# Kernel optimization log

Hardware: AMD Instinct MI355X
Metric: run time of the kernel (lower is better)

## Reference

```python
"""One inference step of a 1-layer hybrid streaming encoder (Hymba-style parallel head groups).

Each layer: h = RMSNorm_pre(x); one combined input projection whose columns are partitioned into
  group A: forgetting attention (FoX), 8 heads x 64, q/k/v + per-head forget-gate logit + SiLU gate path (512)
  group B: differential attention, 4 heads, q/k halves 2x64, values 128, + SiLU gate path (512)
branch outputs (each multiplied by SiLU of its gate path) are concatenated (1024) -> one output projection
-> RMSNorm_post -> added to residual. FoX heads are per-frame causal with the cumulative log-forget bias;
diff heads are chunk-causal (CHUNK=64 block-causal mask) with a T5 relative-position bias table shared by all layers.

Inputs:
  x_prompt (BATCH, SEQ, D_MODEL), x_sample (DEC_BATCH, DEC_SEQ, D_MODEL)
  cache_fox_k, cache_fox_v  (DEPTH, DEC_BATCH, PAST_LEN, FOX_HEADS, FOX_HD)
  cache_fox_logf            (DEPTH, DEC_BATCH, PAST_LEN, FOX_HEADS)
  cache_diff_k              (DEPTH, DEC_BATCH, PAST_LEN, DIFF_HEADS, 2*DIFF_HD)   [k1 | k2]
  cache_diff_v              (DEPTH, DEC_BATCH, PAST_LEN, DIFF_HEADS, 2*DIFF_HD)
  weights (per layer, leading DEPTH axis) and rel_bias (NUM_BUCKETS, DIFF_HEADS) shared across layers.
Output tuple:
  (y_prompt (BATCH,SEQ,D), y_sample (DEC_BATCH,DEC_SEQ,D),
   fox_k_prompt, fox_v_prompt (DEPTH,BATCH,SEQ,FOX_HEADS,FOX_HD), fox_logf_prompt (DEPTH,BATCH,SEQ,FOX_HEADS),
   diff_k_prompt, diff_v_prompt (DEPTH,BATCH,SEQ,DIFF_HEADS,2*DIFF_HD),
   fox_k_sample, fox_v_sample (DEPTH,DEC_BATCH,DEC_SEQ,FOX_HEADS,FOX_HD), fox_logf_sample (DEPTH,DEC_BATCH,DEC_SEQ,FOX_HEADS),
   diff_k_sample, diff_v_sample (DEPTH,DEC_BATCH,DEC_SEQ,DIFF_HEADS,2*DIFF_HD))
"""
import math
import jax, jax.numpy as jnp
from jax import lax
import numpy as np

D_MODEL = 1024
BATCH = 1
SEQ = 16384
DEPTH = 1
DEC_BATCH = 32
DEC_SEQ = 64
PAST_LEN = 4096

CHUNK = 64
QBLOCK = 128
MIX_WIDTH = D_MODEL
FOX_HEADS = 8
FOX_HD = MIX_WIDTH // 2 // FOX_HEADS
FOX_W = FOX_HEADS * FOX_HD
DIFF_HEADS = 4
DIFF_HD = MIX_WIDTH // 2 // (2 * DIFF_HEADS)
DIFF_W = DIFF_HEADS * 2 * DIFF_HD
NUM_BUCKETS = 32
MAX_DISTANCE = 128
EPS = 1e-6
NEG_INF = -1e30
IN_SPLITS = (FOX_W, FOX_W, FOX_W, FOX_HEADS, FOX_W, DIFF_W, DIFF_W, DIFF_W, DIFF_W)
IN_COLS = sum(IN_SPLITS)
SPLIT_POINTS = [int(c) for c in np.cumsum(IN_SPLITS)[:-1]]


def rmsnorm(x, g):
    xf = x.astype(jnp.float32)
    y = xf * lax.rsqrt(jnp.mean(xf * xf, axis=-1, keepdims=True) + EPS)
    return (y * g.astype(jnp.float32)).astype(x.dtype)


def t5_bucket(rel):
    """T5 bidirectional bucket of rel = key_pos - query_pos (int32)."""
    half = NUM_BUCKETS // 2
    max_exact = half // 2
    ret = jnp.where(rel > 0, half, 0)
    n = jnp.abs(rel)
    nf = jnp.maximum(n, 1).astype(jnp.float32)
    large = max_exact + (jnp.log(nf / max_exact) / math.log(MAX_DISTANCE / max_exact)
                         * (half - max_exact)).astype(jnp.int32)
    large = jnp.minimum(large, half - 1)
    return ret + jnp.where(n < max_exact, n, large)


def _to_blocks(a, qb):
    b, sq = a.shape[:2]
    a = a.reshape((b, sq // qb, qb) + a.shape[2:])
    return jnp.moveaxis(a, 1, 0)


def _from_blocks(a):
    a = jnp.moveaxis(a, 0, 1)
    return a.reshape((a.shape[0], a.shape[1] * a.shape[2]) + a.shape[3:])


def fox_attention(q, k, v, cum_q, cum_k, q_pos, k_pos):
    """Forgetting attention. q (B,Sq,H,dh); k,v (B,Sk,H,dh); cum_* = cumulative log-forget (B,S,H) f32.
    logit[t,s] = q_t.k_s/sqrt(dh) + cum[t] - cum[s], mask s <= t (per-frame causal)."""
    qb = min(QBLOCK, q.shape[1])
    scale = FOX_HD ** -0.5
    cum_kT = jnp.swapaxes(cum_k, 1, 2)

    def block(args):
        qi, ci, pi = args
        s = jnp.einsum('bqhd,bkhd->bhqk', qi, k).astype(jnp.float32) * scale
        s = s + jnp.swapaxes(ci, 1, 2)[..., :, None] - cum_kT[..., None, :]
        s = jnp.where(k_pos[None, :] <= pi[:, None], s, NEG_INF)
        p = jax.nn.softmax(s, axis=-1).astype(v.dtype)
        return jnp.einsum('bhqk,bkhd->bqhd', p, v)

    out = lax.map(block, (_to_blocks(q, qb), _to_blocks(cum_q, qb), q_pos.reshape(-1, qb)))
    return _from_blocks(out)


def diff_attention(q1, q2, k1, k2, v, lam, rel_bias, q_pos, k_pos):
    """Differential attention: (softmax(q1k1+b) - lam*softmax(q2k2+b)) v, chunk-causal mask.
    q* (B,Sq,H,dh); k* (B,Sk,H,dh); v (B,Sk,H,2dh); rel_bias (NUM_BUCKETS,H)."""
    qb = min(QBLOCK, q1.shape[1])
    scale = DIFF_HD ** -0.5
    k_chunk = k_pos // CHUNK

    def block(args):
        q1i, q2i, pi = args
        bias = jnp.moveaxis(rel_bias[t5_bucket(k_pos[None, :] - pi[:, None])], -1, 0).astype(jnp.float32)
        mask = k_chunk[None, :] <= (pi // CHUNK)[:, None]

        def probs(qi, ki):
            s = jnp.einsum('bqhd,bkhd->bhqk', qi, ki).astype(jnp.float32) * scale + bias
            return jax.nn.softmax(jnp.where(mask, s, NEG_INF), axis=-1)

        p = probs(q1i, k1) - lam * probs(q2i, k2)
        return jnp.einsum('bhqk,bkhd->bqhd', p.astype(v.dtype), v)

    out = lax.map(block, (_to_blocks(q1, qb), _to_blocks(q2, qb), q_pos.reshape(-1, qb)))
    return _from_blocks(out)


def mixer_layer(x, past, g_pre, w_in, b_f, lq1, lk1, lq2, lk2, subln_g, w_out, g_post, rel_bias, layer_idx):
    """x (B,S,D); past = None or (fox_k, fox_v, fox_logf, diff_k, diff_v) cached rows of P earlier frames."""
    b, s, _ = x.shape
    h = rmsnorm(x, g_pre)
    proj = jnp.einsum('bsd,dc->bsc', h, w_in)
    fq, fk, fv, ff, fg, dq, dk, dv, dg = jnp.split(proj, SPLIT_POINTS, axis=-1)
    fq = fq.reshape(b, s, FOX_HEADS, FOX_HD)
    fk = fk.reshape(b, s, FOX_HEADS, FOX_HD)
    fv = fv.reshape(b, s, FOX_HEADS, FOX_HD)
    logf = jax.nn.log_sigmoid(ff.astype(jnp.float32) + b_f.astype(jnp.float32))
    dq = dq.reshape(b, s, DIFF_HEADS, 2 * DIFF_HD)
    dk = dk.reshape(b, s, DIFF_HEADS, 2 * DIFF_HD)
    dv = dv.reshape(b, s, DIFF_HEADS, 2 * DIFF_HD)
    new_rows = (fk, fv, logf.astype(x.dtype), dk, dv)

    if past is None:
        p_len = 0
        fk_all, fv_all, logf_all, dk_all, dv_all = fk, fv, logf, dk, dv
    else:
        pk, pv, plogf, pdk, pdv = past
        p_len = pk.shape[1]
        fk_all = jnp.concatenate([pk.astype(fk.dtype), fk], axis=1)
        fv_all = jnp.concatenate([pv.astype(fv.dtype), fv], axis=1)
        logf_all = jnp.concatenate([plogf.astype(jnp.float32), logf], axis=1)
        dk_all = jnp.concatenate([pdk.astype(dk.dtype), dk], axis=1)
        dv_all = jnp.concatenate([pdv.astype(dv.dtype), dv], axis=1)
    k_pos = jnp.arange(p_len + s, dtype=jnp.int32)
    q_pos = k_pos[p_len:]

    cum = jnp.cumsum(logf_all, axis=1)
    fox_o = fox_attention(fq, fk_all, fv_all, cum[:, p_len:], cum, q_pos, k_pos).reshape(b, s, FOX_W)

    lam_init = 0.8 - 0.6 * math.exp(-0.3 * layer_idx)
    lam = (jnp.exp(jnp.sum(lq1.astype(jnp.float32) * lk1.astype(jnp.float32)))
           - jnp.exp(jnp.sum(lq2.astype(jnp.float32) * lk2.astype(jnp.float32))) + lam_init)
    diff_o = diff_attention(dq[..., :DIFF_HD], dq[..., DIFF_HD:], dk_all[..., :DIFF_HD], dk_all[..., DIFF_HD:],
                            dv_all, lam, rel_bias, q_pos, k_pos)
    diff_o = (rmsnorm(diff_o, subln_g) * (1.0 - lam_init)).reshape(b, s, DIFF_W)

    mixed = jnp.concatenate([fox_o * jax.nn.silu(fg), diff_o * jax.nn.silu(dg)], axis=-1)
    out = jnp.einsum('bsc,cd->bsd', mixed, w_out)
    return x + rmsnorm(out, g_post), new_rows


def setup_inputs(seed: int = 0) -> dict:
    key = jax.random.key(seed)
    ks = jax.random.split(key, 20)
    f32 = jnp.float32
    cache_shape_f = (DEPTH, DEC_BATCH, PAST_LEN, FOX_HEADS, FOX_HD)
    cache_shape_d = (DEPTH, DEC_BATCH, PAST_LEN, DIFF_HEADS, 2 * DIFF_HD)
    return {
        "x_prompt": jax.random.normal(ks[0], (BATCH, SEQ, D_MODEL), f32),
        "x_sample": jax.random.normal(ks[1], (DEC_BATCH, DEC_SEQ, D_MODEL), f32),
        "cache_fox_k": jax.random.normal(ks[2], cache_shape_f, f32),
        "cache_fox_v": jax.random.normal(ks[3], cache_shape_f, f32),
        "cache_fox_logf": jax.nn.log_sigmoid(3.0 + jax.random.normal(ks[4], (DEPTH, DEC_BATCH, PAST_LEN, FOX_HEADS), f32)),
        "cache_diff_k": jax.random.normal(ks[5], cache_shape_d, f32),
        "cache_diff_v": jax.random.normal(ks[6], cache_shape_d, f32),
        "norm_pre_g": 1.0 + 0.02 * jax.random.normal(ks[7], (DEPTH, D_MODEL), f32),
        "w_in": jax.random.normal(ks[8], (DEPTH, D_MODEL, IN_COLS), f32) * D_MODEL ** -0.5,
        "forget_bias": 3.0 + 0.1 * jax.random.normal(ks[9], (DEPTH, FOX_HEADS), f32),
        "lambda_q1": 0.1 * jax.random.normal(ks[10], (DEPTH, DIFF_HD), f32),
        "lambda_k1": 0.1 * jax.random.normal(ks[11], (DEPTH, DIFF_HD), f32),
        "lambda_q2": 0.1 * jax.random.normal(ks[12], (DEPTH, DIFF_HD), f32),
        "lambda_k2": 0.1 * jax.random.normal(ks[13], (DEPTH, DIFF_HD), f32),
        "subln_g": 1.0 + 0.02 * jax.random.normal(ks[14], (DEPTH, 2 * DIFF_HD), f32),
        "w_out": jax.random.normal(ks[15], (DEPTH, MIX_WIDTH, D_MODEL), f32) * MIX_WIDTH ** -0.5,
        "norm_post_g": 1.0 + 0.02 * jax.random.normal(ks[16], (DEPTH, D_MODEL), f32),
        "rel_bias": 0.5 * jax.random.normal(ks[17], (NUM_BUCKETS, DIFF_HEADS), f32),
    }


def reference(x_prompt, x_sample, cache_fox_k, cache_fox_v, cache_fox_logf, cache_diff_k, cache_diff_v,
              norm_pre_g, w_in, forget_bias, lambda_q1, lambda_k1, lambda_q2, lambda_k2, subln_g, w_out,
              norm_post_g, rel_bias):
    y_p = x_prompt
    y_s = x_sample
    rows_p = []
    rows_s = []
    for l in range(DEPTH):
        params = (norm_pre_g[l], w_in[l], forget_bias[l], lambda_q1[l], lambda_k1[l], lambda_q2[l],
                  lambda_k2[l], subln_g[l], w_out[l], norm_post_g[l], rel_bias)
        y_p, new_p = mixer_layer(y_p, None, *params, l)
        past = (cache_fox_k[l], cache_fox_v[l], cache_fox_logf[l], cache_diff_k[l], cache_diff_v[l])
        y_s, new_s = mixer_layer(y_s, past, *params, l)
        rows_p.append(new_p)
        rows_s.append(new_s)
    fox_k_p = jnp.stack([r[0] for r in rows_p], axis=0)
    fox_v_p = jnp.stack([r[1] for r in rows_p], axis=0)
    fox_logf_p = jnp.stack([r[2] for r in rows_p], axis=0)
    diff_k_p = jnp.stack([r[3] for r in rows_p], axis=0)
    diff_v_p = jnp.stack([r[4] for r in rows_p], axis=0)
    fox_k_s = jnp.stack([r[0] for r in rows_s], axis=0)
    fox_v_s = jnp.stack([r[1] for r in rows_s], axis=0)
    fox_logf_s = jnp.stack([r[2] for r in rows_s], axis=0)
    diff_k_s = jnp.stack([r[3] for r in rows_s], axis=0)
    diff_v_s = jnp.stack([r[4] for r in rows_s], axis=0)
    return (y_p, y_s, fox_k_p, fox_v_p, fox_logf_p, diff_k_p, diff_v_p,
            fox_k_s, fox_v_s, fox_logf_s, diff_k_s, diff_v_s)
```

## Files before the change

### kernel.hip

```cpp
#include <hip/hip_runtime.h>
#include <cstdio>
#include <cstdint>
#define GAS __attribute__((address_space(1)))
#define LAS __attribute__((address_space(3)))
namespace pg8 {
#define PG8_LAS __attribute__((address_space(3)))
typedef unsigned short bf16_t;
typedef short bf16x8 __attribute__((ext_vector_type(8)));
typedef float f32x4 __attribute__((ext_vector_type(4)));
typedef unsigned u32x4 __attribute__((ext_vector_type(4)));
constexpr int BM = 256, BK = 64, HALF = 128, HTB = HALF * BK * 2  , STAGE_BYTES = 8 * HTB, NXCD = 8, WGM = 8;

__host__ __device__ __forceinline__ int lds_byte(int r, int c) { const int st = (r >> 4) * 2 + (c >> 5), rr = r & 15, cc = c & 31, ob = rr * 64 + cc * 2; return st * 1024 + (ob ^ (((ob >> 9) & 1) << 5)); }
__host__ __device__ __forceinline__ void stage_rc(int b, int& R, int& C) { const int st = b / 1024, sb = b % 1024, swz = sb ^ (((sb >> 9) & 1) << 5); R = (st >> 1) * 16 + swz / 64; C = (st & 1) * 32 + (swz % 64) / 2; }
__host__ __device__ __forceinline__ int perm32(int rho) { const int n = rho >> 4, i = rho & 15; return 8 * (i >> 2) + 4 * n + (i & 3); }

struct Unit { int pm, pn; };
struct Gemm { const bf16_t* A; const bf16_t* Bt; int M, N, K; };

struct StaticOrder {
    int nM, nN, nwg, G, c;
    __host__ __device__ void init(int M, int N, int G_, int c_) { nM = M / BM; nN = N / BM; nwg = nM * nN; G = G_; c = c_; }
    __host__ __device__ bool next(int i, Unit& u) const {
        const long L = (long)i * G + c; if (L >= nwg) return false;
// ... 236 lines not shown
__device__ __forceinline__ XcdBarrier xcd_barrier_post(unsigned* bar, volatile LAS unsigned* st) {
    XcdBarrier b; b.bar = bar; b.x = xb_xcc_id(); b.st = st;
    if (threadIdx.x == 0) (void)xb_add(&bar[XB_XCNT(b.x)], 1u);
    return b;
}
__device__ __forceinline__ void xcd_barrier_complete(unsigned* bar, unsigned x, unsigned& nloc, unsigned& nx) {
    const unsigned G = gridDim.x * gridDim.y * gridDim.z;
    unsigned sum, cnt, mine, sp = 0u;
    for (;;) {
        sum = 0u; cnt = 0u; mine = 0u;
#pragma unroll
        for (unsigned j = 0; j < 16; ++j) { const unsigned c = xb_ld(&bar[XB_XCNT(j)]); sum += c; cnt += (c > 0u) ? 1u : 0u; mine = (j == x) ? c : mine; }
        if (sum == G) break;
        __builtin_amdgcn_s_sleep(1);
        if ((++sp & 255u) == 0u) { if (xb_ld(&bar[XB_TMO])) break; if (sp > XB_SPIN_CAP) { atomicAdd(&bar[XB_TMO], 1u); break; } }
    }
    nloc = mine > 0u ? mine : 1u; nx = cnt > 0u ? cnt : 1u;
}

__device__ __forceinline__ void xcd_barrier(const XcdBarrier& b) {
    asm volatile("s_waitcnt vmcnt(0)" ::: "memory");
    __syncthreads();
    if (threadIdx.x == 0) {
        unsigned* bar = b.bar;
        __builtin_amdgcn_s_waitcnt(0);
        unsigned nloc = b.st[0], nx = b.st[1];
        if (nloc == 0u) { xcd_barrier_complete(bar, b.x, nloc, nx); b.st[0] = nloc; b.st[1] = nx; }
        const unsigned old = xb_add(&bar[XB_XSUB(b.x)], 1u);
        const unsigned gen = old / nloc;
        if (old + 1u == (gen + 1u) * nloc) {
            __builtin_amdgcn_fence(__ATOMIC_RELEASE, "agent");
            asm volatile("s_waitcnt vmcnt(0)" ::: "memory");
            const unsigned og = xb_add(&bar[XB_TOP], 1u);
            const unsigned tg = og / nx;
            if (og + 1u == (tg + 1u) * nx) xb_add(&bar[XB_TOPGEN], 1u);
            else XB_SPIN(xb_ld(&bar[XB_TOPGEN]) == tg, bar);
            __builtin_amdgcn_fence(__ATOMIC_ACQUIRE, "agent");
            xb_add(&bar[XB_XGEN(b.x)], 1u);
            asm volatile("s_waitcnt vmcnt(0)" ::: "memory");
        } else {
            XB_SPIN(xb_ld(&bar[XB_XGEN(b.x)]) == gen, bar);
            __builtin_amdgcn_fence(__ATOMIC_ACQUIRE, "agent");
            asm volatile("s_waitcnt vmcnt(0)" ::: "memory");
        }
    }
    __syncthreads();
}

constexpr int NWAVES = 8;
#ifndef LBW
#define LBW 2
#endif
constexpr int D = 1024, NP = 16384, NS = 2048, MT = NP + NS;
constexpr int PAST = 4096, NB = 32;
constexpr int WIN_LD = 4104;
constexpr float EPSN = 1e-6f;
constexpr float LOG2E = 1.4426950408889634f;
constexpr float C2 = 0.125f * LOG2E;
constexpr float NEGBIG = -1e30f;
constexpr float SKIP_THR = 48.0f;
constexpr float RESC_THR = 8.0f;
constexpr size_t O_FKP = 18874368, O_FVP = 27262976, O_LFP = 35651584, O_DKP = 35782656, O_DVP = 44171264, O_FKS = 52559872, O_FVS = 53608448, O_LFS = 54657024, O_DKS = 54673408, O_DVS = 55721984, O_TOTAL = 56770560;
constexpr size_t MiB = 1u << 20;
constexpr size_t WS_CTL = 0, CTL_ZERO_BYTES = 65536;
constexpr size_t WS_WTIN = 2 * MiB, WS_WTOUT = 10 * MiB, WS_LCUM = 12 * MiB, WS_TTOT = 13 * MiB, WS_LC = 14 * MiB, WS_TC = 18 * MiB, WS_SS = 19 * MiB;
constexpr size_t WS_H = 32 * MiB;
constexpr size_t WS_SEG = 68 * MiB, SEG_BYTES = 18 * MiB;
constexpr size_t WS_STASH = 316 * MiB;
constexpr size_t WS_OUTF = 244 * MiB;
constexpr size_t WS_END = 380 * MiB;
constexpr int CW_BAR = 4096;
constexpr int CW_Q0 = 64, CW_Q1 = 128, CW_Q2 = 192, CW_Q3 = 256;
constexpr int CW_FLAGS = 8192;
constexpr int CW_NRM = 512;
constexpr int RING_BYTES = 131072;
constexpr int MISC_OFF = RING_BYTES;
constexpr int LDS_BYTES = 147456;

typedef unsigned short bf16;
typedef unsigned v4u __attribute__((ext_vector_type(4)));
typedef float f32x4 __attribute__((ext_vector_type(4)));
typedef float f32x16 __attribute__((ext_vector_type(16)));
typedef short bf16x8 __attribute__((ext_vector_type(8)));
typedef short s16x4 __attribute__((ext_vector_type(4)));
typedef short v4i16_t __attribute__((ext_vector_type(4)));
#define LDS_WAIT() asm volatile("s_waitcnt lgkmcnt(0)" ::: "memory")

__device__ __forceinline__ unsigned f2bf(float f) { unsigned u = __builtin_bit_cast(unsigned, f); return (u + 0x7fffu + ((u >> 16) & 1u)) >> 16; }
typedef float f32x2_t __attribute__((ext_vector_type(2))); typedef __bf16 bf16x2_t __attribute__((ext_vector_type(2)));
__device__ __forceinline__ unsigned pk2(float lo, float hi) { f32x2_t v = {lo, hi}; bf16x2_t b = __builtin_convertvector(v, bf16x2_t); return __builtin_bit_cast(unsigned, b); }
__device__ __forceinline__ float bf2f(unsigned short b) { return __builtin_bit_cast(float, (unsigned)b << 16); }
__device__ __forceinline__ float wave_sum(float v) {
#pragma unroll
    for (int o = 1; o < 64; o <<= 1) v += __shfl_xor(v, o);
    return v;
}
__device__ __forceinline__ unsigned ldu(const unsigned* p) { return __hip_atomic_load(p, __ATOMIC_RELAXED, __HIP_MEMORY_SCOPE_AGENT); }
__device__ __forceinline__ int crow(int r, int hi) { return (r & 3) + 8 * (r >> 2) + 4 * hi; }

struct Args {
    const float* x_p; const float* x_s; const float* ck; const float* cv; const float* clf; const float* cdk; const float* cdv;
    const float* g_pre; const float* w_in; const float* b_f; const float* lq1; const float* lk1; const float* lq2; const float* lk2;
    const float* subln; const float* w_out; const float* g_post; const float* relb;
    float* out; unsigned char* ws;
};

__device__ __forceinline__ void p0_transpose_item(const float* W, int ldw, int K, int nblk, int split, int skip, bf16* WT, LAS float* scr, int item, int lane) {
    const int kb = item / nblk, nb = item % nblk, k0 = 64 * kb, n0 = 32 * nb, w0 = n0 + (n0 >= split ? skip : 0);
#pragma unroll 8
    for (int i = 0; i < 32; ++i) { const int kk = 2 * i + (lane >> 5); scr[kk * 33 + (lane & 31)] = W[(size_t)(k0 + kk) * ldw + w0 + (lane & 31)]; }
    LDS_WAIT(); asm volatile("" ::: "memory");
    const int c = lane & 7;
#pragma unroll
    for (int j = 0; j < 4; ++j) { const int n = (lane >> 3) + 8 * j; const LAS float* s = scr + (8 * c) * 33 + n;
        v4u o; o.x = pk2(s[0 * 33], s[1 * 33]); o.y = pk2(s[2 * 33], s[3 * 33]); o.z = pk2(s[4 * 33], s[5 * 33]); o.w = pk2(s[6 * 33], s[7 * 33]);
        *(v4u*)(WT + (size_t)(n0 + n) * K + k0 + 8 * c) = o; }
    LDS_WAIT(); asm volatile("" ::: "memory");
}

__device__ __forceinline__ void p0_prologue(const Args& A, LAS unsigned char* lds, int vcu, int G) {
    const int tid = threadIdx.x, lane = tid & 63, wave = __builtin_amdgcn_readfirstlane(tid >> 6);
    const int gw = vcu * NWAVES + wave, NGW = G * NWAVES;
    {
        LAS float* scr = (LAS float*)(lds + wave * 16384);
        bf16* WTin = (bf16*)(A.ws + WS_WTIN); bf16* WTout = (bf16*)(A.ws + WS_WTOUT);
        constexpr int I_IN = (D / 64) * (4096 / 32), I_OUT = (D / 64) * (D / 32);
        for (int it = gw; it < I_IN + I_OUT; it += NGW) {
            if (it < I_IN) p0_transpose_item(A.w_in, WIN_LD, D, 4096 / 32, 1536, 8, WTin, scr, it, lane);
            else p0_transpose_item(A.w_out, D, D, D / 32, 1 << 30, 0, WTout, scr, it - I_IN, lane);
        }
    }
    {
        float* LC = (float*)(A.ws + WS_LC); float* TC = (float*)(A.ws + WS_TC);
        for (int ch = gw; ch < NB * 64; ch += NGW) {
            const float* src = A.clf + (size_t)ch * 512 + lane * 8;
            f32x4 a = *(const f32x4*)src, b = *(const f32x4*)(src + 4);
            float v[8] = {a[0], a[1], a[2], a[3], b[0], b[1], b[2], b[3]};
#pragma unroll
            for (int o = 1; o < 64; o <<= 1) {
#pragma unroll
                for (int j = 0; j < 8; ++j) { const float t = __shfl_up(v[j], o); if (lane >= o) v[j] += t; }
            }
            float* dst = LC + (size_t)ch * 512 + lane * 8;
            *(f32x4*)dst = (f32x4){v[0], v[1], v[2], v[3]}; *(f32x4*)(dst + 4) = (f32x4){v[4], v[5], v[6], v[7]};
            if (lane == 63) { float* t = TC + (size_t)ch * 8; *(f32x4*)t = (f32x4){v[0], v[1], v[2], v[3]}; *(f32x4*)(t + 4) = (f32x4){v[4], v[5], v[6], v[7]}; }
        }
    }
    __syncthreads();
    {
        LAS float* wff = (LAS float*)lds;
        LAS float* lfb = (LAS float*)(lds + 32768);
        for (int i = tid; i < 1024 * 8; i += 512) wff[i] = A.w_in[(size_t)(i >> 3) * WIN_LD + 1536 + (i & 7)];
        __syncthreads();
        bf16* H = (bf16*)(A.ws + WS_H); float* LCUM = (float*)(A.ws + WS_LCUM); float* TTOT = (float*)(A.ws + WS_TTOT);
        f32x4 g[4];
#pragma unroll
        for (int j = 0; j < 4; ++j) g[j] = *(const f32x4*)(A.g_pre + 4 * lane + 256 * j);
        const float bfv = A.b_f[lane & 7];
        for (int blk = vcu; blk < MT / 64; blk += G) {
            for (int i = 0; i < 8; ++i) {
                const int rl = wave * 8 + i, row = blk * 64 + rl;
                const float* xr = (row < NP) ? (A.x_p + (size_t)row * D) : (A.x_s + (size_t)(row - NP) * D);
                f32x4 v[4]; float s = 0.f;
#pragma unroll
                for (int j = 0; j < 4; ++j) { v[j] = *(const f32x4*)(xr + 4 * lane + 256 * j); s += (v[j][0] * v[j][0] + v[j][1] * v[j][1]) + (v[j][2] * v[j][2] + v[j][3] * v[j][3]); }
                const float rstd = 1.0f / sqrtf(wave_sum(s) * (1.0f / D) + EPSN);
                float ff[8] = {0.f, 0.f, 0.f, 0.f, 0.f, 0.f, 0.f, 0.f};
                unsigned long long* o8 = (unsigned long long*)(H + (size_t)row * D) + lane;
#pragma unroll
                for (int j = 0; j < 4; ++j) {
                    const f32x4 hv = v[j] * rstd * g[j];
                    o8[64 * j] = (unsigned long long)pk2(hv[0], hv[1]) | ((unsigned long long)pk2(hv[2], hv[3]) << 32);
#pragma unroll
                    for (int e = 0; e < 4; ++e) { const LAS float* wr = wff + (size_t)(256 * j + 4 * lane + e) * 8; const f32x4 w0 = *(const LAS f32x4*)wr, w1 = *(const LAS f32x4*)(wr + 4);
                        ff[0] += hv[e] * w0[0]; ff[1] += hv[e] * w0[1]; ff[2] += hv[e] * w0[2]; ff[3] += hv[e] * w0[3];
                        ff[4] += hv[e] * w1[0]; ff[5] += hv[e] * w1[1]; ff[6] += hv[e] * w1[2]; ff[7] += hv[e] * w1[3]; }
                }
                float z = 0.f;
#pragma unroll
                for (int j = 0; j < 8; ++j) { const float t = wave_sum(ff[j]); z = ((lane & 7) == j) ? t : z; }
                z += bfv;
                const float lf = fminf(z, 0.f) - log1pf(expf(-fabsf(z)));
                if (lane < 8) { lfb[rl * 8 + lane] = lf;
                    if (row < NP) A.out[O_LFP + (size_t)row * 8 + lane] = lf; else A.out[O_LFS + (size_t)(row - NP) * 8 + lane] = lf; }
            }
            __syncthreads();
            if (tid < 8) { float run = 0.f;
                for (int r = 0; r < 64; ++r) { run += lfb[r * 8 + tid]; LCUM[(size_t)(blk * 64 + r) * 8 + tid] = run; }
                TTOT[blk * 8 + tid] = run; }
            __syncthreads();
        }
    }
}

constexpr int AL_K = 0, AL_V = 16384, AL_STG = 0, AL_CK = 65536, AL_WSF = 66048, AL_TOT = 68096, AL_DD = 69184, AL_TAB = 70272, AL_MISC = 73344;

__device__ __forceinline__ s16x4 vtr(const LAS unsigned char* p) { return __builtin_bit_cast(s16x4, __builtin_amdgcn_ds_read_tr16_b64_v4i16((LAS v4i16_t*)p)); }
__device__ __forceinline__ bf16x8 cvt8(const f32x4 a, const f32x4 b) {
    v4u w; w.x = pk2(a[0], a[1]); w.y = pk2(a[2], a[3]); w.z = pk2(b[0], b[1]); w.w = pk2(b[2], b[3]); return __builtin_bit_cast(bf16x8, w); }

struct AttnCtx {
    const bf16 *QF, *KF, *VF, *GF, *DQ, *DK, *DV, *GD; bf16* MIX;
    const float *LCUM, *TTOT, *LC, *TC;
    const float *ck, *cv, *cdk, *cdv;
    const float* subln; float lam; float* stash; const unsigned* nrm; unsigned* flags;
};

template <int KIND>
__device__ __forceinline__ void attn_unit(const AttnCtx& C, int u, LAS unsigned char* lds) {
    constexpr bool FOX = (KIND == 0 || KIND == 2), SAMPLE = (KIND >= 2);
    constexpr int DV = FOX ? 64 : 128, NDB = DV / 32, NMAP = FOX ? 1 : 2, NVC = DV / 64;
    int tid = threadIdx.x; asm volatile("" : "+v"(tid));
    const int lane = tid & 63, r32 = lane & 31, hi = lane >> 5; const int wid = __builtin_amdgcn_readfirstlane(tid >> 6);
    int h, qb = 0, b = 0, NT, qrow, qpos, tref, umap = 0;
    if (KIND == 0) { h = u & 7; qb = 63 - (u >> 3); }
    else if (KIND == 1) { umap = u >> 8; h = u & 3; qb = 63 - ((u & 255) >> 2); }
    else if (KIND == 2) { h = u & 7; b = u >> 3; }
    else { h = u & 3; b = u >> 2; }
    if (!SAMPLE) { NT = 4 * qb + 4; qrow = 256 * qb + 32 * wid + r32; qpos = qrow; tref = 4 * qb; }
    else { NT = 65; qrow = NP + b * 64 + 32 * (wid & 1) + r32; qpos = PAST + 32 * (wid & 1) + r32; tref = 64; }
    const bool compute_wave = SAMPLE ? (wid < 2) : true;
    LAS float* ckt = (LAS float*)(lds + AL_CK); LAS float* wsf = (LAS float*)(lds + AL_WSF) + wid * 64;
    LAS float* tot = (LAS float*)(lds + AL_TOT); LAS float* dd = (LAS float*)(lds + AL_DD); const LAS float* tab = (const LAS float*)(lds + AL_TAB) + h * 192;
    float cq = 0.f;
    if (FOX) {
        __syncthreads();
        for (int c = tid; c < NT; c += 512) { float t;
            if (!SAMPLE) t = C.TTOT[c * 8 + h]; else t = (c < 64) ? C.TC[(size_t)(b * 64 + c) * 8 + h] : C.TTOT[(256 + b) * 8 + h];
            tot[c] = t; }
        __syncthreads();
        if (wid == 0) {
            float loc[4]; float run = 0.f;
#pragma unroll
            for (int j = 0; j < 4; ++j) { const int c = tref - 1 - (4 * lane + j); const float v = (c >= 0) ? tot[c] : 0.f; run += v; loc[j] = run; }
            float incl = run;
#pragma unroll
            for (int o = 1; o < 64; o <<= 1) { const float t = __shfl_up(incl, o); if (lane >= o) incl += t; }
            const float excl = incl - run;
#pragma unroll
            for (int j = 0; j < 4; ++j) { const int c = tref - 1 - (4 * lane + j); if (c >= 0) dd[c] = -(excl + loc[j]); }
            if (lane == 0) { float s = 0.f; dd[tref] = 0.f; for (int c = tref + 1; c < NT; ++c) { s += tot[c - 1]; dd[c] = s; } }
            if (KIND == 0) {
                const float qn2 = __uint_as_float(ldu(C.nrm + h * 2)) + __uint_as_float(ldu(C.nrm + h * 2 + 1)), kn2 = __uint_as_float(ldu(C.nrm + 16 + h * 2)) + __uint_as_float(ldu(C.nrm + 16 + h * 2 + 1));
                const float thr_nat = (SKIP_THR + 2.0f * 1.01f * sqrtf(qn2 * kn2)) * (1.0f / LOG2E);
                const float lq0 = __uint_as_float(ldu((const unsigned*)(C.LCUM + (size_t)(256 * qb) * 8 + h)));
                LDS_WAIT();
                int cnt = 0;
#pragma unroll
                for (int j = 0; j < 4; ++j) { const int c = tref - 1 - (4 * lane + j); if (c >= 0 && (lq0 - dd[c + 1]) <= -thr_nat) ++cnt; }
#pragma unroll
                for (int o = 1; o < 64; o <<= 1) cnt += __shfl_xor(cnt, o);
                if (lane == 0) ((LAS int*)(lds + AL_MISC))[8] = cnt;
            }
        }
        __syncthreads();
        const int qc = SAMPLE ? 64 : (qrow >> 6);
        cq = (dd[qc] + C.LCUM[(size_t)qrow * 8 + h]) * LOG2E;
    }
    int t_start = 0;
    if (KIND == 0) t_start = ((const LAS int*)(lds + AL_MISC))[8];
    const int kkey = (tid & 7) + 8 * (tid >> 6), kc = (tid >> 3) & 7; const int kdst = kc * 1024 + kkey * 16;
    const int map_lo = (KIND == 1) ? umap : 0, map_hi = (KIND == 1) ? umap + 1 : NMAP;
    for (int map = map_lo; map < map_hi; ++map) {
        bf16x8 qr[4];
        { const bf16* qsrc = FOX ? (C.QF + (size_t)qrow * 512 + h * 64) : (C.DQ + (size_t)qrow * 512 + h * 128 + map * 64);
#pragma unroll
          for (int d0 = 0; d0 < 4; ++d0) qr[d0] = *(const bf16x8*)(qsrc + d0 * 16 + hi * 8); }
        f32x16 o[NDB];
#pragma unroll
        for (int d = 0; d < NDB; ++d) o[d] = (f32x16){0.f,0.f,0.f,0.f,0.f,0.f,0.f,0.f,0.f,0.f,0.f,0.f,0.f,0.f,0.f,0.f};
        float m_run = NEGBIG, l_run = 0.f;
        v4u kraw[2]; v4u vraw[NVC][2]; float ckraw = 0.f;
        kraw[0] = (v4u){0,0,0,0}; kraw[1] = (v4u){0,0,0,0};
#pragma unroll
        for (int i = 0; i < NVC; ++i) { vraw[i][0] = (v4u){0,0,0,0}; vraw[i][1] = (v4u){0,0,0,0}; }
        auto stage_load = [&](int t) {
            const bool f32src = SAMPLE && (t < 64);
            if (f32src) {
                const float* kp;
                if (FOX) kp = C.ck + ((size_t)(b * PAST + t * 64 + kkey) * 8 + h) * 64 + kc * 8;
                else kp = C.cdk + ((size_t)(b * PAST + t * 64 + kkey) * 4 + h) * 128 + map * 64 + kc * 8;
                kraw[0] = *(const v4u*)kp; kraw[1] = *(const v4u*)(kp + 4);
#pragma unroll
                for (int i = 0; i < NVC; ++i) { const int idx = tid + 512 * i, vkey = idx / (DV / 8), vc = idx % (DV / 8);
                    const float* vp = FOX ? (C.cv + ((size_t)(b * PAST + t * 64 + vkey) * 8 + h) * 64 + vc * 8) : (C.cdv + ((size_t)(b * PAST + t * 64 + vkey) * 4 + h) * 128 + vc * 8);
                    vraw[i][0] = *(const v4u*)vp; vraw[i][1] = *(const v4u*)(vp + 4); }
            } else {
                const size_t krow = SAMPLE ? (size_t)(NP + b * 64 + kkey) : (size_t)(t * 64 + kkey);
                const bf16* kp = FOX ? (C.KF + krow * 512 + h * 64 + kc * 8) : (C.DK + krow * 512 + h * 128 + map * 64 + kc * 8);
                kraw[0] = *(const v4u*)kp;
#pragma unroll
                for (int i = 0; i < NVC; ++i) { const int idx = tid + 512 * i, vkey = idx / (DV / 8), vc = idx % (DV / 8);
                    const size_t vrow = SAMPLE ? (size_t)(NP + b * 64 + vkey) : (size_t)(t * 64 + vkey);
                    const bf16* vp = FOX ? (C.VF + vrow * 512 + h * 64 + vc * 8) : (C.DV + vrow * 512 + h * 128 + vc * 8);
                    vraw[i][0] = *(const v4u*)vp; }
            }
            if (FOX && tid < 64) {
                float lv;
                if (SAMPLE) lv = (t < 64) ? C.LC[(size_t)(b * PAST + t * 64 + tid) * 8 + h] : C.LCUM[(size_t)(NP + b * 64 + tid) * 8 + h];
                else lv = C.LCUM[(size_t)(t * 64 + tid) * 8 + h];
                ckraw = lv;
            }
        };
        auto stage_write = [&](int t, int buf) {
            const bool f32src = SAMPLE && (t < 64);
            LAS unsigned char* kb = lds + AL_K + buf * 8192; LAS unsigned char* vb = lds + AL_V + buf * 16384;
            if (f32src) *(LAS bf16x8*)(kb + kdst) = cvt8(__builtin_bit_cast(f32x4, kraw[0]), __builtin_bit_cast(f32x4, kraw[1])); else *(LAS v4u*)(kb + kdst) = kraw[0];
#pragma unroll
            for (int i = 0; i < NVC; ++i) { const int idx = tid + 512 * i, vkey = idx / (DV / 8), vc = idx % (DV / 8);
                const int vdst = (vc >> 2) * 4096 + (vkey >> 4) * 1024 + (vkey & 15) * 64 + (vc & 3) * 16;
                if (f32src) *(LAS bf16x8*)(vb + vdst) = cvt8(__builtin_bit_cast(f32x4, vraw[i][0]), __builtin_bit_cast(f32x4, vraw[i][1])); else *(LAS v4u*)(vb + vdst) = vraw[i][0]; }
            if (FOX && tid < 64) ckt[buf * 64 + tid] = (dd[t] + ckraw) * LOG2E;
        };
        __syncthreads();
        stage_load(t_start); stage_write(t_start, t_start & 1);
        __syncthreads();
        for (int t = t_start; t < NT; ++t) {
            const int buf = t & 1;
            if (t + 1 < NT) stage_load(t + 1);
            if (compute_wave) {
                const LAS unsigned char* kt = lds + AL_K + buf * 8192; const LAS unsigned char* vt = lds + AL_V + buf * 16384;
                f32x16 p0, p1;
                if (FOX) {
#pragma unroll
                    for (int gq = 0; gq < 4; ++gq) { const f32x4 a = *(const LAS f32x4*)(ckt + buf * 64 + 8 * gq + 4 * hi), bq = *(const LAS f32x4*)(ckt + buf * 64 + 32 + 8 * gq + 4 * hi);
#pragma unroll
                        for (int e = 0; e < 4; ++e) { p0[4 * gq + e] = cq - a[e]; p1[4 * gq + e] = cq - bq[e]; } }
                } else {
                    const bool far_t = SAMPLE ? (t <= 61) : (t <= 4 * qb - 3);
                    const float c15 = far_t ? tab[0] : 0.f;
#pragma unroll
                    for (int r = 0; r < 16; ++r) { p0[r] = c15; p1[r] = c15; }
                }
                const LAS unsigned char* kbp = kt + hi * 1024 + r32 * 16;
#pragma unroll
                for (int d0 = 0; d0 < 4; ++d0) {
                    const bf16x8 b0 = *(const LAS bf16x8*)(kbp + d0 * 2048), b1 = *(const LAS bf16x8*)(kbp + d0 * 2048 + 512);
                    p0 = __builtin_amdgcn_mfma_f32_32x32x16_bf16(b0, qr[d0], p0, 0, 0, 0);
                    p1 = __builtin_amdgcn_mfma_f32_32x32x16_bf16(b1, qr[d0], p1, 0, 0, 0);
                }
                if (!FOX) {
                    const bool far_t = SAMPLE ? (t <= 61) : (t <= 4 * qb - 3);
#ifndef T_NONEAR
                    if (!far_t) {
#pragma unroll
                        for (int r = 0; r < 16; ++r) { const int rel0 = t * 64 + crow(r, hi) - qpos; int i0 = rel0 < -128 ? -128 : rel0; i0 = i0 > 63 ? 63 : i0; int i1 = rel0 + 32 < -128 ? -128 : rel0 + 32; i1 = i1 > 63 ? 63 : i1;
                            p0[r] += tab[i0 + 128]; p1[r] += tab[i1 + 128]; }
                    }
#endif
                    if (!SAMPLE) { if (t > (qpos >> 6)) {
#pragma unroll
                        for (int r = 0; r < 16; ++r) { p0[r] = NEGBIG; p1[r] = NEGBIG; } } }
                } else {
                    const bool band = SAMPLE ? (t == 64) : (t >= 4 * qb);
                    if (band) { const int kb0 = (SAMPLE ? PAST : t * 64);
#pragma unroll
                        for (int r = 0; r < 16; ++r) { const int kv = kb0 + crow(r, hi); if (kv > qpos) p0[r] = NEGBIG; if (kv + 32 > qpos) p1[r] = NEGBIG; } }
                }
                float rm = fmaxf(p0[0], p1[0]);
#pragma unroll
                for (int r = 1; r < 16; ++r) rm = fmaxf(rm, fmaxf(p0[r], p1[r]));
                rm = fmaxf(rm, __shfl_xor(rm, 32));
                if (__any(rm > m_run + RESC_THR)) {
                    const float m_new = fmaxf(m_run, rm); const float alpha = __builtin_amdgcn_exp2f(m_run - m_new); m_run = m_new;
                    l_run *= alpha;
                    if (hi == 0) wsf[r32] = alpha;
#pragma unroll
                    for (int gq = 0; gq < 4; ++gq) { const f32x4 a = *(const LAS f32x4*)(wsf + 8 * gq + 4 * hi);
#pragma unroll
                        for (int d = 0; d < NDB; ++d)
#pragma unroll
                            for (int e = 0; e < 4; ++e) o[d][4 * gq + e] *= a[e]; }
                }
                float rs = 0.f;
#pragma unroll
                for (int r = 0; r < 16; ++r) { p0[r] = __builtin_amdgcn_exp2f(p0[r] - m_run); p1[r] = __builtin_amdgcn_exp2f(p1[r] - m_run); rs += p0[r] + p1[r]; }
                l_run += rs;
                v4u pw[4];
                pw[0] = (v4u){pk2(p0[0], p0[1]), pk2(p0[2], p0[3]), pk2(p0[4], p0[5]), pk2(p0[6], p0[7])};
                pw[1] = (v4u){pk2(p0[8], p0[9]), pk2(p0[10], p0[11]), pk2(p0[12], p0[13]), pk2(p0[14], p0[15])};
                pw[2] = (v4u){pk2(p1[0], p1[1]), pk2(p1[2], p1[3]), pk2(p1[4], p1[5]), pk2(p1[6], p1[7])};
                pw[3] = (v4u){pk2(p1[8], p1[9]), pk2(p1[10], p1[11]), pk2(p1[12], p1[13]), pk2(p1[14], p1[15])};
                const LAS unsigned char* vp = vt + ((lane >> 4) & 1) * 32 + (lane & 3) * 8 + (4 * hi + ((lane & 15) >> 2)) * 64;
#pragma unroll
                for (int d = 0; d < NDB; ++d)
#pragma unroll
                    for (int ks = 0; ks < 4; ++ks) {
                        const s16x4 lo = vtr(vp + d * 4096 + ks * 1024), hh = vtr(vp + d * 4096 + ks * 1024 + 512);
                        const bf16x8 vf = (bf16x8){lo[0], lo[1], lo[2], lo[3], hh[0], hh[1], hh[2], hh[3]};
                        o[d] = __builtin_amdgcn_mfma_f32_32x32x16_bf16(__builtin_bit_cast(bf16x8, pw[ks]), vf, o[d], 0, 0, 0);
                        if (ks == 3) __builtin_amdgcn_sched_barrier(0);
                    }
            }
            if (t + 1 < NT) stage_write(t + 1, buf ^ 1);
            __syncthreads();
        }
        if (compute_wave) {
            int tidf = threadIdx.x; asm volatile("" : "+v"(tidf));
            const int lanef = tidf & 63;
            float lt = l_run + __shfl_xor(l_run, 32);
            const float inv = 1.0f / lt;
            if (hi == 0) wsf[r32] = inv;
            float rinv[16];
#pragma unroll
            for (int gq = 0; gq < 4; ++gq) { const f32x4 a = *(const LAS f32x4*)(wsf + 8 * gq + 4 * hi); rinv[4 * gq] = a[0]; rinv[4 * gq + 1] = a[1]; rinv[4 * gq + 2] = a[2]; rinv[4 * gq + 3] = a[3]; }
            const int rowb = SAMPLE ? (NP + b * 64 + 32 * (wid & 1)) : (256 * qb + 32 * wid);
            if (!FOX && map == 0) {
                const size_t slot = (KIND == 1) ? (size_t)(256 + (u & 255)) : (size_t)blockIdx.x;
                f32x4* st = (f32x4*)(C.stash + (slot * 512 + tidf) * (NDB * 16));
#pragma unroll
                for (int d = 0; d < NDB; ++d)
#pragma unroll
                    for (int gq = 0; gq < 4; ++gq) st[d * 4 + gq] = (f32x4){o[d][4 * gq] * rinv[4 * gq], o[d][4 * gq + 1] * rinv[4 * gq + 1], o[d][4 * gq + 2] * rinv[4 * gq + 2], o[d][4 * gq + 3] * rinv[4 * gq + 3]};
                if (KIND == 1) {
                    asm volatile("s_waitcnt vmcnt(0)" ::: "memory");
                    __syncthreads();
                    if (tidf == 0) { __builtin_amdgcn_fence(__ATOMIC_RELEASE, "agent"); asm volatile("s_waitcnt vmcnt(0)" ::: "memory");
                        __hip_atomic_store(C.flags + 16 * (u & 255), 1u, __ATOMIC_RELAXED, __HIP_MEMORY_SCOPE_AGENT); }
                }
            } else {
                LAS bf16* stg = (LAS bf16*)(lds + AL_STG) + wid * (32 * DV);
                if (FOX) {
#pragma unroll
                    for (int d = 0; d < NDB; ++d)
#pragma unroll
                        for (int r = 0; r < 16; ++r) stg[crow(r, hi) * DV + 32 * d + r32] = (bf16)f2bf(o[d][r] * rinv[r]);
                } else {
                    const size_t slot = (KIND == 1) ? (size_t)(256 + (u & 255)) : (size_t)blockIdx.x;
                    if (KIND == 1) {
                        if (tidf == 0) { unsigned sp = 0; while (__hip_atomic_load(C.flags + 16 * (u & 255), __ATOMIC_RELAXED, __HIP_MEMORY_SCOPE_AGENT) == 0u) { __builtin_amdgcn_s_sleep(8); if (++sp > (1u << 22)) break; }
                            __builtin_amdgcn_fence(__ATOMIC_ACQUIRE, "agent"); asm volatile("s_waitcnt vmcnt(0)" ::: "memory"); }
                        __syncthreads();
                    }
                    const f32x4* st = (const f32x4*)(C.stash + (slot * 512 + tidf) * (NDB * 16));
#pragma unroll
                    for (int d = 0; d < NDB; ++d)
#pragma unroll
                        for (int gq = 0; gq < 4; ++gq) { const f32x4 s1 = st[d * 4 + gq];
#pragma unroll
                            for (int e = 0; e < 4; ++e) { const int r = 4 * gq + e; stg[crow(r, hi) * DV + 32 * d + r32] = (bf16)f2bf(s1[e] - C.lam * (o[d][r] * rinv[r])); } }
                }
                LDS_WAIT(); asm volatile("" ::: "memory");
                constexpr int LPR = DV / 8;
                constexpr int RPP = 64 / LPR;
                const int cl = lanef % LPR;
#pragma unroll
                for (int ps = 0; ps < 32 / RPP; ++ps) {
                    const int rl = ps * RPP + lanef / LPR; const size_t row = (size_t)(rowb + rl);
                    const v4u sv = *(const LAS v4u*)(stg + rl * DV + cl * 8);
                    float xv[8];
                    xv[0] = __builtin_bit_cast(float, sv.x << 16); xv[1] = __builtin_bit_cast(float, sv.x & 0xffff0000u); xv[2] = __builtin_bit_cast(float, sv.y << 16); xv[3] = __builtin_bit_cast(float, sv.y & 0xffff0000u);
                    xv[4] = __builtin_bit_cast(float, sv.z << 16); xv[5] = __builtin_bit_cast(float, sv.z & 0xffff0000u); xv[6] = __builtin_bit_cast(float, sv.w << 16); xv[7] = __builtin_bit_cast(float, sv.w & 0xffff0000u);
                    const bf16* gp = FOX ? (C.GF + row * 512 + h * 64 + cl * 8) : (C.GD + row * 512 + h * 128 + cl * 8);
                    const v4u gv = *(const v4u*)gp;
                    float gg[8];
                    gg[0] = __builtin_bit_cast(float, gv.x << 16); gg[1] = __builtin_bit_cast(float, gv.x & 0xffff0000u); gg[2] = __builtin_bit_cast(float, gv.y << 16); gg[3] = __builtin_bit_cast(float, gv.y & 0xffff0000u);
                    gg[4] = __builtin_bit_cast(float, gv.z << 16); gg[5] = __builtin_bit_cast(float, gv.z & 0xffff0000u); gg[6] = __builtin_bit_cast(float, gv.w << 16); gg[7] = __builtin_bit_cast(float, gv.w & 0xffff0000u);
                    if (!FOX) {
                        float sq = 0.f;
#pragma unroll
                        for (int e = 0; e < 8; ++e) sq += xv[e] * xv[e];
#pragma unroll
                        for (int s = 1; s < LPR; s <<= 1) sq += __shfl_xor(sq, s);
                        const float rs = (1.0f / sqrtf(sq * (1.0f / 128.0f) + EPSN)) * 0.8f;
                        const f32x4 s0 = *(const f32x4*)(C.subln + cl * 8), s1 = *(const f32x4*)(C.subln + cl * 8 + 4);
#pragma unroll
                        for (int e = 0; e < 4; ++e) { xv[e] *= rs * s0[e]; xv[4 + e] *= rs * s1[e]; }
                    }
                    v4u ov; ov.x = pk2(xv[0] * gg[0], xv[1] * gg[1]); ov.y = pk2(xv[2] * gg[2], xv[3] * gg[3]); ov.z = pk2(xv[4] * gg[4], xv[5] * gg[5]); ov.w = pk2(xv[6] * gg[6], xv[7] * gg[7]);
                    bf16* op = FOX ? (C.MIX + row * 1024 + h * 64 + cl * 8) : (C.MIX + row * 1024 + 512 + h * 128 + cl * 8);
                    *(v4u*)op = ov;
                }
            }
        }
    }
}

template <int KIND>
__device__ __forceinline__ void attn_queue(const AttnCtx& C, unsigned* head, int nunits, LAS unsigned char* lds) {
    volatile LAS unsigned* slot = (volatile LAS unsigned*)(lds + AL_MISC);
    for (;;) {
        __syncthreads();
        if (threadIdx.x == 0) slot[0] = __hip_atomic_fetch_add(head, 1u, __ATOMIC_RELAXED, __HIP_MEMORY_SCOPE_AGENT);
        __syncthreads();
        const unsigned u = slot[0];
        if (u >= (unsigned)nunits) break;
        attn_unit<KIND>(C, (int)u, lds);
    }
}

__device__ __forceinline__ int t5_bucket(int rel) {
    const int n = rel < 0 ? -rel : rel; int bk;
    if (n < 8) bk = n; else bk = n < 12 ? 8 : n < 16 ? 9 : n < 23 ? 10 : n < 32 ? 11 : n < 46 ? 12 : n < 64 ? 13 : n < 91 ? 14 : 15;
    return bk + (rel > 0 ? 16 : 0);
}

__global__ void __launch_bounds__(NWAVES * 64, LBW) fwd_kernel(Args A) {
    extern __shared__ __attribute__((aligned(16))) unsigned char lds_raw[];
    LAS unsigned char* lds = (LAS unsigned char*)lds_raw;
    const int tid = threadIdx.x, lane = tid & 63; const int wave = __builtin_amdgcn_readfirstlane(tid >> 6);
    const int G = gridDim.x; const int bx = blockIdx.x; const int vcu = (G % 8 == 0) ? (bx % 8) * (G / 8) + bx / 8 : bx;
    volatile LAS unsigned* MISC = (volatile LAS unsigned*)(lds + MISC_OFF);
    for (int i = tid; i < (LDS_BYTES - MISC_OFF) / 4; i += NWAVES * 64) MISC[i] = 0u;
    __syncthreads();
    unsigned* ctl = (unsigned*)(A.ws + WS_CTL);
    XcdBarrier bar = xcd_barrier_post(ctl + CW_BAR, MISC + 8);

    p0_prologue(A, lds, vcu, G);
    xcd_barrier(bar);

    {
        pg8::Gemm g{(const pg8::bf16_t*)(A.ws + WS_H), (const pg8::bf16_t*)(A.ws + WS_WTIN), MT, 4096, D};
        pg8::StaticOrder S; S.init(MT, 4096, G, bx);
        pg8::EpiIn E{(pg8::bf16_t*)(A.ws + WS_SEG), SEG_BYTES / 2, A.out, C2, ctl + CW_NRM};
        pg8::gemm_phase<pg8::EpiIn, pg8::StaticOrder, true, true>(lds, g, S, E);
    }
    xcd_barrier(bar);

    {
        AttnCtx C;
        C.QF = (const bf16*)(A.ws + WS_SEG); C.KF = C.QF + SEG_BYTES / 2; C.VF = C.KF + SEG_BYTES / 2; C.GF = C.VF + SEG_BYTES / 2;
        C.DQ = C.GF + SEG_BYTES / 2; C.DK = C.DQ + SEG_BYTES / 2; C.DV = C.DK + SEG_BYTES / 2; C.GD = C.DV + SEG_BYTES / 2;
        C.MIX = (bf16*)(A.ws + WS_H);
        C.LCUM = (const float*)(A.ws + WS_LCUM); C.TTOT = (const float*)(A.ws + WS_TTOT); C.LC = (const float*)(A.ws + WS_LC); C.TC = (const float*)(A.ws + WS_TC);
        C.ck = A.ck; C.cv = A.cv; C.cdk = A.cdk; C.cdv = A.cdv; C.subln = A.subln; C.stash = (float*)(A.ws + WS_STASH); C.nrm = ctl + CW_NRM; C.flags = ctl + CW_FLAGS;
        LAS float* tabw = (LAS float*)(lds + AL_TAB); LAS float* misc = (LAS float*)(lds + AL_MISC);
        if (wave == 0) {
            const float a = wave_sum(A.lq1[lane] * A.lk1[lane]), c = wave_sum(A.lq2[lane] * A.lk2[lane]);
            if (lane == 0) misc[4] = expf(a) - expf(c) + 0.2f;
        }
        for (int i = tid; i < 4 * 192; i += 512) { const int hh = i / 192, rel = (i % 192) - 128; tabw[i] = A.relb[t5_bucket(rel) * 4 + hh] * LOG2E; }
        __syncthreads();
        C.lam = misc[4];
#ifndef NO_K1
        attn_queue<1>(C, ctl + CW_Q0, 512, lds);
#endif
#ifdef PROBE_PD2
        attn_queue<1>(C, ctl + 768, 512, lds);
#endif
#ifdef PROBE_S2
        attn_queue<3>(C, ctl + 832, 128, lds);
        attn_queue<2>(C, ctl + 896, 256, lds);
#endif
#ifndef NO_K3
        attn_queue<3>(C, ctl + CW_Q1, 128, lds);
#endif
#ifndef NO_K2
        attn_queue<2>(C, ctl + CW_Q2, 256, lds);
#endif
#ifndef NO_K0
        attn_queue<0>(C, ctl + CW_Q3, 512, lds);
#endif
    }
    xcd_barrier(bar);

    {
        pg8::Gemm g{(const pg8::bf16_t*)(A.ws + WS_H), (const pg8::bf16_t*)(A.ws + WS_WTOUT), MT, D, D};
        pg8::StaticOrder S; S.init(MT, D, G, bx);
        pg8::EpiOut E{(float*)(A.ws + WS_OUTF), (float*)(A.ws + WS_SS)};
        pg8::gemm_phase<pg8::EpiOut, pg8::StaticOrder, true, true>(lds, g, S, E);
    }
    xcd_barrier(bar);

    {
        const float* OUTF = (const float*)(A.ws + WS_OUTF); const float* SS = (const float*)(A.ws + WS_SS);
        const int gw = vcu * NWAVES + wave, NGW = G * NWAVES;
        f32x4 g[4];
#pragma unroll
        for (int j = 0; j < 4; ++j) g[j] = *(const f32x4*)(A.g_post + 4 * lane + 256 * j);
        for (int row = gw; row < MT; row += NGW) {
            const float sv = (lane < 16) ? SS[(size_t)row * 16 + lane] : 0.f;
            const float rstd = 1.0f / sqrtf(wave_sum(sv) * (1.0f / D) + EPSN);
            const float* xr = (row < NP) ? (A.x_p + (size_t)row * D) : (A.x_s + (size_t)(row - NP) * D);
            const float* orow = OUTF + (size_t)row * D; float* yr = A.out + (size_t)row * D;
#pragma unroll
            for (int j = 0; j < 4; ++j) { const f32x4 xv = *(const f32x4*)(xr + 4 * lane + 256 * j), ov = *(const f32x4*)(orow + 4 * lane + 256 * j);
                *(f32x4*)(yr + 4 * lane + 256 * j) = xv + ov * rstd * g[j]; }
        }
    }
}

extern "C" void kernel_launch(void* const* d_in, const int* in_sizes, int n_in, void* d_out, int out_size, void* d_ws, size_t ws_size, hipStream_t stream) {
    static int grid = 0;
    if (grid == 0) {
        if (n_in != 18 || in_sizes[0] != NP * D || (size_t)out_size != O_TOTAL || ws_size < WS_END) {
            fprintf(stderr, "kernel_launch: unexpected shapes: n_in %d in0 %d out %d ws %zu; nothing launched\n", n_in, n_in > 0 ? in_sizes[0] : -1, out_size, ws_size); grid = -1; return; }
        int dev = 0, cus = 0, per_cu = 0;
        if (hipGetDevice(&dev) != hipSuccess || hipDeviceGetAttribute(&cus, hipDeviceAttributeMultiprocessorCount, dev) != hipSuccess) { grid = -1; return; }
        if (hipFuncSetAttribute((const void*)fwd_kernel, hipFuncAttributeMaxDynamicSharedMemorySize, LDS_BYTES) != hipSuccess) { fprintf(stderr, "kernel_launch: hipFuncSetAttribute failed\n"); grid = -1; return; }
        if (hipOccupancyMaxActiveBlocksPerMultiprocessor(&per_cu, (const void*)fwd_kernel, NWAVES * 64, LDS_BYTES) != hipSuccess || per_cu < 1) {
            fprintf(stderr, "kernel_launch: occupancy query says %d blocks per CU; nothing launched\n", per_cu); (void)hipGetLastError(); grid = -1; return; }
        grid = cus;
    }
    if (grid < 0) return;
    (void)hipMemsetAsync((char*)d_ws + WS_CTL, 0, CTL_ZERO_BYTES, stream);
    Args a{};
    a.x_p = (const float*)d_in[0]; a.x_s = (const float*)d_in[1]; a.ck = (const float*)d_in[2]; a.cv = (const float*)d_in[3]; a.clf = (const float*)d_in[4];
    a.cdk = (const float*)d_in[5]; a.cdv = (const float*)d_in[6]; a.g_pre = (const float*)d_in[7]; a.w_in = (const float*)d_in[8]; a.b_f = (const float*)d_in[9];
    a.lq1 = (const float*)d_in[10]; a.lk1 = (const float*)d_in[11]; a.lq2 = (const float*)d_in[12]; a.lk2 = (const float*)d_in[13]; a.subln = (const float*)d_in[14];
    a.w_out = (const float*)d_in[15]; a.g_post = (const float*)d_in[16]; a.relb = (const float*)d_in[17];
    a.out = (float*)d_out; a.ws = (unsigned char*)d_ws;
    hipLaunchKernelGGL(fwd_kernel, dim3(grid), dim3(NWAVES * 64), LDS_BYTES, stream, a);
    const hipError_t le = hipPeekAtLastError();
    if (le != hipSuccess) fprintf(stderr, "kernel_launch: launch failed: %s\n", hipGetErrorName(le));
}
```

Measured before the change: 1.321 ms.

## Software-pipeline PV matmul one tile behind QK for half the waves using triple-buffered V

V staging in shared memory goes from double to triple buffering. In the prompt path, waves 4 and up now run the P·V MFMA for the previous key tile before the QK/softmax of the current tile. The aim is to stagger the two wave groups so MFMA and exp/softmax work from different waves overlap. This costs more LDS for V, keeps the packed P registers live across iterations, and adds a final drain step and an extra barrier. Disabled-by-default probe macros that repeat phases are also added.

Measured after the change: 1.275 ms. 1.04x faster.

```diff
diff --git a/kernel.hip b/kernel.hip
--- a/kernel.hip
+++ b/kernel.hip
@@ -562,9 +562,9 @@
                 ckraw = lv;
             }
         };
-        auto stage_write = [&](int t, int buf) {
+        auto stage_write = [&](int t, int buf, int vbuf) {
             const bool f32src = SAMPLE && (t < 64);
-            LAS unsigned char* kb = lds + AL_K + buf * 8192; LAS unsigned char* vb = lds + AL_V + buf * 16384;
+            LAS unsigned char* kb = lds + AL_K + buf * 8192; LAS unsigned char* vb = lds + AL_V + vbuf * 16384;
             if (f32src) *(LAS bf16x8*)(kb + kdst) = cvt8(__builtin_bit_cast(f32x4, kraw[0]), __builtin_bit_cast(f32x4, kraw[1])); else *(LAS v4u*)(kb + kdst) = kraw[0];
 #pragma unroll
             for (int i = 0; i < NVC; ++i) { const int idx = tid + 512 * i, vkey = idx / (DV / 8), vc = idx % (DV / 8);
@@ -573,13 +573,31 @@
             if (FOX && tid < 64) ckt[buf * 64 + tid] = (dd[t] + ckraw) * LOG2E;
         };
         __syncthreads();
-        stage_load(t_start); stage_write(t_start, t_start & 1);
+        const bool grpB = (!SAMPLE) && (wid >= 4);
+        v4u pw[4]; pw[0] = (v4u){0,0,0,0}; pw[1] = pw[0]; pw[2] = pw[0]; pw[3] = pw[0];
+        auto pv_step = [&](int vslot) {
+            const LAS unsigned char* vt = lds + AL_V + vslot * 16384;
+                const LAS unsigned char* vp = vt + ((lane >> 4) & 1) * 32 + (lane & 3) * 8 + (4 * hi + ((lane & 15) >> 2)) * 64;
+#pragma unroll
+                for (int d = 0; d < NDB; ++d)
+#pragma unroll
+                    for (int ks = 0; ks < 4; ++ks) {
+                        const s16x4 lo = vtr(vp + d * 4096 + ks * 1024), hh = vtr(vp + d * 4096 + ks * 1024 + 512);
+                        const bf16x8 vf = (bf16x8){lo[0], lo[1], lo[2], lo[3], hh[0], hh[1], hh[2], hh[3]};
+                        o[d] = __builtin_amdgcn_mfma_f32_32x32x16_bf16(__builtin_bit_cast(bf16x8, pw[ks]), vf, o[d], 0, 0, 0);
+                        if (ks == 3) __builtin_amdgcn_sched_barrier(0);
+                    }
+        };
+        int vs_prev = 0, vs_cur = 0, vs_next = 1;
+        stage_load(t_start); stage_write(t_start, t_start & 1, 0);
         __syncthreads();
         for (int t = t_start; t < NT; ++t) {
             const int buf = t & 1;
             if (t + 1 < NT) stage_load(t + 1);
             if (compute_wave) {
-                const LAS unsigned char* kt = lds + AL_K + buf * 8192; const LAS unsigned char* vt = lds + AL_V + buf * 16384;
+                if (grpB && t > t_start) pv_step(vs_prev);
+                {
+                const LAS unsigned char* kt = lds + AL_K + buf * 8192;
                 f32x16 p0, p1;
                 if (FOX) {
 #pragma unroll
@@ -636,25 +654,19 @@
 #pragma unroll
                 for (int r = 0; r < 16; ++r) { p0[r] = __builtin_amdgcn_exp2f(p0[r] - m_run); p1[r] = __builtin_amdgcn_exp2f(p1[r] - m_run); rs += p0[r] + p1[r]; }
                 l_run += rs;
-                v4u pw[4];
                 pw[0] = (v4u){pk2(p0[0], p0[1]), pk2(p0[2], p0[3]), pk2(p0[4], p0[5]), pk2(p0[6], p0[7])};
                 pw[1] = (v4u){pk2(p0[8], p0[9]), pk2(p0[10], p0[11]), pk2(p0[12], p0[13]), pk2(p0[14], p0[15])};
                 pw[2] = (v4u){pk2(p1[0], p1[1]), pk2(p1[2], p1[3]), pk2(p1[4], p1[5]), pk2(p1[6], p1[7])};
                 pw[3] = (v4u){pk2(p1[8], p1[9]), pk2(p1[10], p1[11]), pk2(p1[12], p1[13]), pk2(p1[14], p1[15])};
-                const LAS unsigned char* vp = vt + ((lane >> 4) & 1) * 32 + (lane & 3) * 8 + (4 * hi + ((lane & 15) >> 2)) * 64;
-#pragma unroll
-                for (int d = 0; d < NDB; ++d)
-#pragma unroll
-                    for (int ks = 0; ks < 4; ++ks) {
-                        const s16x4 lo = vtr(vp + d * 4096 + ks * 1024), hh = vtr(vp + d * 4096 + ks * 1024 + 512);
-                        const bf16x8 vf = (bf16x8){lo[0], lo[1], lo[2], lo[3], hh[0], hh[1], hh[2], hh[3]};
-                        o[d] = __builtin_amdgcn_mfma_f32_32x32x16_bf16(__builtin_bit_cast(bf16x8, pw[ks]), vf, o[d], 0, 0, 0);
-                        if (ks == 3) __builtin_amdgcn_sched_barrier(0);
-                    }
+                }
+                if (!grpB) pv_step(vs_cur);
             }
-            if (t + 1 < NT) stage_write(t + 1, buf ^ 1);
+            if (t + 1 < NT) stage_write(t + 1, buf ^ 1, vs_next);
             __syncthreads();
-        }
+            vs_prev = vs_cur; vs_cur = vs_next; vs_next = (vs_next == 2) ? 0 : vs_next + 1;
+        }
+        if (grpB) pv_step(vs_prev);
+        __syncthreads();
         if (compute_wave) {
             int tidf = threadIdx.x; asm volatile("" : "+v"(tidf));
             const int lanef = tidf & 63;
@@ -767,6 +779,9 @@
     XcdBarrier bar = xcd_barrier_post(ctl + CW_BAR, MISC + 8);
 
     p0_prologue(A, lds, vcu, G);
+#ifdef PROBE_P0
+    __syncthreads(); p0_prologue(A, lds, vcu, G);
+#endif
     xcd_barrier(bar);
 
     {
@@ -774,6 +789,9 @@
         pg8::StaticOrder S; S.init(MT, 4096, G, bx);
         pg8::EpiIn E{(pg8::bf16_t*)(A.ws + WS_SEG), SEG_BYTES / 2, A.out, C2, ctl + CW_NRM};
         pg8::gemm_phase<pg8::EpiIn, pg8::StaticOrder, true, true>(lds, g, S, E);
+#ifdef PROBE_P1
+        __syncthreads(); pg8::gemm_phase<pg8::EpiIn, pg8::StaticOrder, true, true>(lds, g, S, E);
+#endif
     }
     xcd_barrier(bar);
 
@@ -811,6 +829,9 @@
 #ifndef NO_K0
         attn_queue<0>(C, ctl + CW_Q3, 512, lds);
 #endif
+#ifdef PROBE_PF2
+        attn_queue<0>(C, ctl + 960, 512, lds);
+#endif
     }
     xcd_barrier(bar);
 
@@ -819,6 +840,9 @@
         pg8::StaticOrder S; S.init(MT, D, G, bx);
         pg8::EpiOut E{(float*)(A.ws + WS_OUTF), (float*)(A.ws + WS_SS)};
         pg8::gemm_phase<pg8::EpiOut, pg8::StaticOrder, true, true>(lds, g, S, E);
+#ifdef PROBE_P3
+        __syncthreads(); pg8::gemm_phase<pg8::EpiOut, pg8::StaticOrder, true, true>(lds, g, S, E);
+#endif
     }
     xcd_barrier(bar);
 
```
